# Kernel tuning notes

Hardware: AMD Instinct MI355X
Metric: run time of the kernel (lower is better)

## Reference

```python
"""Hybrid bidirectional encoder trunk: DEPTH layers of parallel head-group token mixing
(differential attention | LongNet dilated sliding-window attention | 2-D neighbourhood attention)
followed by a gated conv-MLP, every sub-layer adaLN-modulated by a per-sequence vector c.

Inputs:  x (BATCH, SEQ, D_MODEL) float32, c (BATCH, D_MODEL) float32, plus per-layer parameters.
Output:  (BATCH, SEQ, D_MODEL) float32.
"""
import math
import jax, jax.numpy as jnp
from jax import lax
import numpy as np

D_MODEL = 1024
BATCH = 2
SEQ = 16384
DEPTH = 2

HEAD_DIM = 64
MIX_WIDTH = D_MODEL
N_HEADS_TOTAL = MIX_WIDTH // HEAD_DIM
N_HEADS_DIFF = N_HEADS_TOTAL // 4
N_HEADS_DIL = (N_HEADS_TOTAL - N_HEADS_DIFF) // 2
N_HEADS_NA = N_HEADS_TOTAL - N_HEADS_DIFF - N_HEADS_DIL
DIFF_QK_DIM = HEAD_DIM // 2
DIL_PATTERNS = ((128, 1), (512, 4), (2048, 16))
GRID_W = 64
NA_KH = 8
NA_KW = 16
D_FF = 2816
CONV_W = 3
ROPE_THETA = 10000.0
Q_BLOCK = 128
EPS = 1e-6
NEG = -1e30


def rms_norm(x, g):
    xf = x.astype(jnp.float32)
    y = xf * lax.rsqrt(jnp.mean(xf * xf, axis=-1, keepdims=True) + EPS)
    return y.astype(x.dtype) * g


def rope(x, pos):
    half = x.shape[-1] // 2
    inv = ROPE_THETA ** (-jnp.arange(half, dtype=jnp.float32) / half)
    ang = pos[..., None] * inv
    cos, sin = jnp.cos(ang), jnp.sin(ang)
    x1 = x[..., :half].astype(jnp.float32)
    x2 = x[..., half:].astype(jnp.float32)
    return jnp.concatenate([x1 * cos - x2 * sin, x2 * cos + x1 * sin], axis=-1).astype(x.dtype)


def diff_attention(q, k, v, diff_lambda, subln_g, layer_idx):
    B, H, S, _, DQK = q.shape
    DH = v.shape[-1]
    lam_init = 0.8 - 0.6 * math.exp(-0.3 * layer_idx)
    lq1, lk1, lq2, lk2 = diff_lambda[0], diff_lambda[1], diff_lambda[2], diff_lambda[3]
    lam = (jnp.exp(jnp.sum(lq1 * lk1).astype(jnp.float32))
           - jnp.exp(jnp.sum(lq2 * lk2).astype(jnp.float32)) + lam_init)
    scale = DQK ** -0.5
    n_blk = S // Q_BLOCK
    qb = q.reshape(B, H, n_blk, Q_BLOCK, 2, DQK).transpose(2, 0, 1, 3, 4, 5)

    def block(qi):
        s = jnp.einsum('bhqmd,bhkmd->bhmqk', qi, k).astype(jnp.float32) * scale
        p = jax.nn.softmax(s, axis=-1)
        a = p[:, :, 0] - lam * p[:, :, 1]
        return jnp.einsum('bhqk,bhkd->bhqd', a.astype(v.dtype), v)

    o = lax.map(block, qb)
    o = o.transpose(1, 2, 0, 3, 4).reshape(B, H, S, DH)
    return rms_norm(o, subln_g) * (1.0 - lam_init)


def banded_window_attention(q, k, v, r):
    lead = q.shape[:-2]
    L, DH = q.shape[-2:]
    n = -(-L // r)
    padl = [(0, 0)] * len(lead)
    qb = jnp.pad(q, padl + [(0, n * r - L), (0, 0)]).reshape(*lead, n, r, DH)

    def key_blocks(t):
        tp = jnp.pad(t, padl + [(r, (n + 1) * r - L), (0, 0)]).reshape(*lead, n + 2, r, DH)
        return jnp.concatenate([tp[..., :-2, :, :], tp[..., 1:-1, :, :], tp[..., 2:, :, :]], axis=-2)

    kb, vb = key_blocks(k), key_blocks(v)
    qi = jnp.arange(r)[:, None]
    kj = jnp.arange(3 * r)[None, :]
    key_pos = jnp.arange(n)[:, None, None] * r - r + kj
    mask = (kj >= qi) & (kj <= qi + 2 * r) & (key_pos >= 0) & (key_pos < L)
    s = jnp.einsum('...nqd,...nkd->...nqk', qb, kb).astype(jnp.float32) * (DH ** -0.5)
    s = jnp.where(mask, s, NEG)
    m = jnp.max(s, axis=-1, keepdims=True)
    p = jnp.exp(s - m)
    den = jnp.sum(p, axis=-1)
    o = jnp.einsum('...nqk,...nkd->...nqd', (p / den[..., None]).astype(v.dtype), vb)
    lse = m[..., 0] + jnp.log(den)
    return o.reshape(*lead, n * r, DH)[..., :L, :], lse.reshape(*lead, n * r)[..., :L]


def dilated_attention(q, k, v):
    B, H, S, DH = q.shape
    outs, lses = [], []
    for window, dil in DIL_PATTERNS:
        r = window // (2 * dil)
        L = S // dil

        def split(t):
            return t.reshape(B, H, L, dil, DH).transpose(0, 1, 3, 2, 4)

        o, lse = banded_window_attention(split(q), split(k), split(v), r)
        outs.append(o.transpose(0, 1, 3, 2, 4).reshape(B, H, S, DH))
        lses.append(lse.transpose(0, 1, 3, 2).reshape(B, H, S))
    w = jax.nn.softmax(jnp.stack(lses, axis=0), axis=0)
    out = jnp.sum(w[..., None] * jnp.stack(outs, axis=0).astype(jnp.float32), axis=0)
    return out.astype(q.dtype)


def neighborhood_attention(q, k, v, rpb):
    B, H, S, DH = q.shape
    rows = S // GRID_W
    kh = min(NA_KH, rows)
    kw = NA_KW
    qg = q.reshape(B, H, rows, GRID_W, DH)
    kg = k.reshape(B, H, rows, GRID_W, DH)
    vg = v.reshape(B, H, rows, GRID_W, DH)
    r = jnp.arange(rows)
    row_start = jnp.clip(r - kh // 2, 0, rows - kh)
    key_rows = row_start[:, None] + jnp.arange(kh)[None, :]
    kr = kg[:, :, key_rows]
    vr = vg[:, :, key_rows]
    col = jnp.arange(GRID_W)
    col_start = jnp.clip(col - kw // 2, 0, GRID_W - kw)
    col_mask = (col[None, :] >= col_start[:, None]) & (col[None, :] < col_start[:, None] + kw)
    dr = key_rows - r[:, None] + (NA_KH - 1)
    dc = jnp.clip(col[None, :] - col[:, None], -(kw - 1), kw - 1) + (NA_KW - 1)
    bias = rpb[:, dr[:, None, :, None], dc[None, :, None, :]]
    s = jnp.einsum('bhrqd,bhrjkd->bhrqjk', qg, kr).astype(jnp.float32) * (DH ** -0.5)
    s = s + bias[None].astype(jnp.float32)
    s = jnp.where(col_mask[:, None, :], s, NEG)
    p = jax.nn.softmax(s.reshape(B, H, rows, GRID_W, kh * GRID_W), axis=-1)
    o = jnp.einsum('bhrqn,bhrnd->bhrqd', p.astype(v.dtype), vr.reshape(B, H, rows, kh * GRID_W, DH))
    return o.reshape(B, H, S, DH)


def hybrid_mixer(h, w_in, diff_lambda, diff_subln, na_rpb, w_out, layer_idx):
    B, S, _ = h.shape
    proj = h @ w_in
    wa, wb, wc = N_HEADS_DIFF * HEAD_DIM, N_HEADS_DIL * HEAD_DIM, N_HEADS_NA * HEAD_DIM
    offs = np.cumsum([wa, wa, wa, wb, wb, wb, wc, wc, wc])[:-1].tolist()
    qa, ka, va, qb, kb, vb, qc, kc, vc = jnp.split(proj, offs, axis=-1)
    pos = jnp.arange(S, dtype=jnp.float32)

    def heads(t, n_h):
        return t.reshape(B, S, n_h, HEAD_DIM).transpose(0, 2, 1, 3)

    def diff_heads(t):
        return t.reshape(B, S, N_HEADS_DIFF, 2, DIFF_QK_DIM).transpose(0, 2, 1, 3, 4)

    def merge(o):
        return o.transpose(0, 2, 1, 3).reshape(B, S, -1)

    o_a = diff_attention(rope(diff_heads(qa), pos[:, None]), rope(diff_heads(ka), pos[:, None]),
                         heads(va, N_HEADS_DIFF), diff_lambda, diff_subln, layer_idx)
    o_b = dilated_attention(rope(heads(qb, N_HEADS_DIL), pos), rope(heads(kb, N_HEADS_DIL), pos),
                            heads(vb, N_HEADS_DIL))
    o_c = neighborhood_attention(heads(qc, N_HEADS_NA), heads(kc, N_HEADS_NA), heads(vc, N_HEADS_NA), na_rpb)
    o = jnp.concatenate([merge(o_a), merge(o_b), merge(o_c)], axis=-1)
    return o @ w_out


def conv_glu_ffn(h, w_up, conv_w, conv_b, w_down):
    S = h.shape[1]
    g, u = jnp.split(h @ w_up, 2, axis=-1)
    pad = CONV_W // 2
    gp = jnp.pad(g, ((0, 0), (pad, pad), (0, 0)))
    gc = conv_b
    for j in range(CONV_W):
        gc = gc + gp[:, j:j + S] * conv_w[j]
    return (jax.nn.silu(gc) * u) @ w_down


def setup_inputs(seed: int = 0) -> dict:
    key = jax.random.key(seed)
    ks = jax.random.split(key, 16)
    D = D_MODEL

    def nrm(k, shape, s):
        return jax.random.normal(k, shape, jnp.float32) * s

    return {
        "x": nrm(ks[0], (BATCH, SEQ, D), 1.0),
        "c": nrm(ks[1], (BATCH, D), 1.0),
        "w_ada": nrm(ks[2], (DEPTH, D, 6 * D), 0.5 * D ** -0.5),
        "b_ada": nrm(ks[3], (DEPTH, 6 * D), 0.02),
        "g_attn": 1.0 + nrm(ks[4], (DEPTH, D), 0.02),
        "w_in": nrm(ks[5], (DEPTH, D, 3 * MIX_WIDTH), D ** -0.5),
        "diff_lambda": nrm(ks[6], (DEPTH, 4, DIFF_QK_DIM), 0.1),
        "diff_subln": 1.0 + nrm(ks[7], (DEPTH, HEAD_DIM), 0.02),
        "na_rpb": nrm(ks[8], (DEPTH, N_HEADS_NA, 2 * NA_KH - 1, 2 * NA_KW - 1), 0.1),
        "w_out": nrm(ks[9], (DEPTH, MIX_WIDTH, D), MIX_WIDTH ** -0.5),
        "g_ffn": 1.0 + nrm(ks[10], (DEPTH, D), 0.02),
        "w_up": nrm(ks[11], (DEPTH, D, 2 * D_FF), D ** -0.5),
        "conv_w": nrm(ks[12], (DEPTH, CONV_W, D_FF), CONV_W ** -0.5),
        "conv_b": nrm(ks[13], (DEPTH, D_FF), 0.02),
        "w_down": nrm(ks[14], (DEPTH, D_FF, D), D_FF ** -0.5),
        "g_final": 1.0 + nrm(ks[15], (D,), 0.02),
    }


def reference(x, c, w_ada, b_ada, g_attn, w_in, diff_lambda, diff_subln, na_rpb, w_out,
              g_ffn, w_up, conv_w, conv_b, w_down, g_final):
    for l in range(DEPTH):
        mod = jax.nn.silu(c) @ w_ada[l] + b_ada[l]
        sh_a, sc_a, gt_a, sh_f, sc_f, gt_f = [m[:, None, :] for m in jnp.split(mod, 6, axis=-1)]
        h = rms_norm(x, g_attn[l]) * (1.0 + sc_a) + sh_a
        x = x + gt_a * hybrid_mixer(h, w_in[l], diff_lambda[l], diff_subln[l], na_rpb[l], w_out[l], l)
        h = rms_norm(x, g_ffn[l]) * (1.0 + sc_f) + sh_f
        x = x + gt_f * conv_glu_ffn(h, w_up[l], conv_w[l], conv_b[l], w_down[l])
    return rms_norm(x, g_final)
```

## Files before the change

kernel.hip:

```cpp
#include <hip/hip_runtime.h>
#include <hip/hip_cooperative_groups.h>
#include <cstdio>
#include <cstring>
namespace cg = cooperative_groups;

#ifndef COOP
#define COOP 1
#endif

#define DI __device__ __forceinline__
#define LAS __attribute__((address_space(3)))
typedef unsigned short u16;
using bf16x8 = __attribute__((ext_vector_type(8))) short;
using s16x4  = __attribute__((ext_vector_type(4))) short;
using f32x16 = __attribute__((ext_vector_type(16))) float;
using f32x4  = __attribute__((ext_vector_type(4))) float;
typedef __bf16 bf2_t __attribute__((ext_vector_type(2)));
typedef float f2_t __attribute__((ext_vector_type(2)));
#define MFMA32(a, b, c) __builtin_amdgcn_mfma_f32_32x32x16_bf16((a), (b), (c), 0, 0, 0)

constexpr int S = 16384, NTOK = 32768, DFF = 2816, NPROJ = 3072;
constexpr int NTHR = 512, NWAVE = 8;
constexpr float LOG2E = 1.4426950408889634f;
constexpr float QSCALE_DIFF = 0.25503486164919736f;
// ... 176 lines not shown
#pragma unroll
    for (int i = 0; i < 4; ++i) v[i] = xr[lane + i * 64];
    float ss = 0.f;
#pragma unroll
    for (int i = 0; i < 4; ++i) ss += v[i].x * v[i].x + v[i].y * v[i].y + v[i].z * v[i].z + v[i].w * v[i].w;
    ss = wave_sum(ss);
    const float inv = rsqrtf(ss * (1.f / 1024.f) + 1e-6f);
#pragma unroll
    for (int i = 0; i < 4; ++i) {
      const int col = (lane + i * 64) * 4;
      const float4 g4 = *(const float4*)(g + col);
      if (MODE == 0) {
        const float4 sc4 = *(const float4*)(modl + b * 6144 + sc_off + col);
        const float4 sh4 = *(const float4*)(modl + b * 6144 + sh_off + col);
        float y0 = v[i].x * inv * g4.x * (1.f + sc4.x) + sh4.x;
        float y1 = v[i].y * inv * g4.y * (1.f + sc4.y) + sh4.y;
        float y2 = v[i].z * inv * g4.z * (1.f + sc4.z) + sh4.z;
        float y3 = v[i].w * inv * g4.w * (1.f + sc4.w) + sh4.w;
        *(uint2*)(hout + (size_t)row * 1024 + col) = make_uint2(pack2(y0, y1), pack2(y2, y3));
      } else {
        float4 y; y.x = v[i].x * inv * g4.x; y.y = v[i].y * inv * g4.y; y.z = v[i].z * inv * g4.z; y.w = v[i].w * inv * g4.w;
        *(float4*)(fout + (size_t)row * 1024 + col) = y;
      }
    }
  }
}

namespace pg8 {
constexpr int BM = 256, BK = 64, HALF = 128, HTB = HALF * BK * 2, NXCD = 8, WGM = 8;
DI int lds_byte(int r, int c) { const int st = (r >> 4) * 2 + (c >> 5), rr = r & 15, cc = c & 31, ob = rr * 64 + cc * 2; return st * 1024 + (ob ^ (((ob >> 9) & 1) << 5)); }
DI void stage_rc(int b, int& R, int& C) { const int st = b / 1024, sb = b % 1024, swz = sb ^ (((sb >> 9) & 1) << 5); R = (st >> 1) * 16 + swz / 64; C = (st & 1) * 32 + (swz % 64) / 2; }
struct Unit { int pm, pn; };
struct StaticOrder {
  int nM, nN, nwg, G, c;
  DI void init(int nM_, int nN_, int G_, int c_) { nM = nM_; nN = nN_; nwg = nM * nN; G = G_; c = c_; }
  DI bool next(int i, Unit& u) const {
    const long L = (long)i * G + c; if (L >= nwg) return false;
    int wgid = (int)L; { const int q = nwg / NXCD, r = nwg % NXCD, xcd = wgid % NXCD, off = wgid / NXCD; wgid = (xcd < r ? xcd * (q + 1) : r * (q + 1) + (xcd - r) * q) + off; }
    const int nig = WGM * nN, gid = wgid / nig, fm = gid * WGM, gsz = (nM - fm) < WGM ? (nM - fm) : WGM;
    u.pm = fm + ((wgid % nig) % gsz); u.pn = (wgid % nig) / gsz; return true;
  }
};
struct AMapPlain { static constexpr int HALF_ROWS = 128; static DI int row(int R) { return R; } static DI long tile_row0(int pm) { return (long)pm * 256; } };
struct AMapHalo  { static constexpr int HALF_ROWS = 124; static DI int row(int R) { return 62 * (R >> 6) + (R & 63); } static DI long tile_row0(int pm) { const int b = pm / 67, ti = pm % 67; return (long)b * S + 248 * ti - 1; } };

template <class AMap, class Epi>
DI void gemm_phase(LAS unsigned char* lds, const u16* Aptr, const u16* Btptr, int K, const StaticOrder& SO, const Epi& E) {
  const int tid = otid(), wid = __builtin_amdgcn_readfirstlane(tid >> 6), lane = tid & 63, wr = wid >> 2, wc = wid & 3, fr = lane & 15, fq = lane >> 4;
  const int nt = K / BK;
  unsigned voffA[2], voffB[2];
#pragma unroll
  for (int i = 0; i < 2; ++i) { int R, C; stage_rc(tid * 16 + i * 8192, R, C);
    voffA[i] = (unsigned)(AMap::row(R) * K + C) * 2u; voffB[i] = (unsigned)(R * K + C) * 2u; }
  const size_t kstep = (size_t)(BK * 2);
  const size_t hstepA = (size_t)AMap::HALF_ROWS * K * 2, hstepB = (size_t)HALF * K * 2;
  const size_t tstepB = 2 * hstepB;
  const size_t rowB = (size_t)K * 2;
  const unsigned ldsw = (unsigned)wid * 1024u;
  const int aoff = lds_byte(wr * 64 + fr, fq * 8), boff = lds_byte(wc * 32 + fr, fq * 8);
#define PG8_SA(b, h) (((b) * 2 + (h)) * HTB)
#define PG8_SB(b, h) ((4 + (b) * 2 + (h)) * HTB)
#define PG8_STAGE(bufoff, gbase, voff) do { _Pragma("unroll") for (int _i = 0; _i < 2; ++_i) \
        __builtin_amdgcn_global_load_lds((const unsigned*)((const char*)(gbase) + (voff)[_i]), (LAS unsigned*)(lds + (bufoff) + ldsw + _i * 8192), 16, 0, 0); } while (0)
#define PG8_LDA(dst, b, h) do { _Pragma("unroll") for (int m = 0; m < 4; ++m) _Pragma("unroll") for (int k = 0; k < 2; ++k) dst[m][k] = *(const LAS bf16x8*)(lds + PG8_SA(b, h) + aoff + m * 2048 + k * 1024); } while (0)
#define PG8_LDB(dst, b, h) do { _Pragma("unroll") for (int n = 0; n < 2; ++n) _Pragma("unroll") for (int k = 0; k < 2; ++k) dst[n][k] = *(const LAS bf16x8*)(lds + PG8_SB(b, h) + boff + n * 2048 + k * 1024); } while (0)
#define PG8_MMA(ai, bj, At, Bt) do { __builtin_amdgcn_s_setprio(1); _Pragma("unroll") for (int m = 0; m < 4; ++m) _Pragma("unroll") for (int n = 0; n < 2; ++n) _Pragma("unroll") for (int k = 0; k < 2; ++k) \
        acc[ai][bj][m][n] = __builtin_amdgcn_mfma_f32_16x16x32_bf16(Bt[n][k], At[m][k], acc[ai][bj][m][n], 0, 0, 0); __builtin_amdgcn_s_setprio(0); } while (0)
#define PG8_WAIT_V(n) asm volatile("s_waitcnt vmcnt(" #n ")" ::: "memory")
#define PG8_WAIT_L(n) asm volatile("s_waitcnt lgkmcnt(" #n ")" ::: "memory")
#define PG8_BAR __builtin_amdgcn_s_barrier()
#define PG8_SCHED __builtin_amdgcn_sched_barrier(0)
  Unit cur, nxt; int ui = 0;
  if (!SO.next(0, cur)) return;
  f32x4 acc[2][2][4][2];
#pragma unroll
  for (int a = 0; a < 2; ++a)
#pragma unroll
    for (int b = 0; b < 2; ++b)
#pragma unroll
      for (int m = 0; m < 4; ++m)
#pragma unroll
        for (int n = 0; n < 2; ++n) acc[a][b][m][n] = (f32x4){0.f, 0.f, 0.f, 0.f};
  bf16x8 At[4][2], B0[2][2], B1[2][2];
  const char* cA = (const char*)Aptr + AMap::tile_row0(cur.pm) * (long)rowB; const char* cB = (const char*)Btptr + (size_t)cur.pn * tstepB;
  PG8_STAGE(PG8_SB(0, 0), cB, voffB); PG8_STAGE(PG8_SA(0, 0), cA, voffA); PG8_STAGE(PG8_SB(0, 1), cB + hstepB, voffB); PG8_STAGE(PG8_SA(0, 1), cA + hstepA, voffA);
  if (wr == 1) PG8_BAR;
  PG8_WAIT_V(4); PG8_BAR;
  PG8_STAGE(PG8_SB(1, 0), cB + kstep, voffB); PG8_STAGE(PG8_SA(1, 0), cA + kstep, voffA); PG8_STAGE(PG8_SB(1, 1), cB + hstepB + kstep, voffB);
  PG8_WAIT_V(6); PG8_BAR;
  for (;;) {
    const bool has_next = SO.next(ui + 1, nxt);
    const char* nA = has_next ? (const char*)Aptr + AMap::tile_row0(nxt.pm) * (long)rowB : cA; const char* nB = has_next ? (const char*)Btptr + (size_t)nxt.pn * tstepB : cB;
    for (int t = 0; t < nt; t += 2) {
      const bool last = (t == nt - 2);
      const char* a1 = cA + (size_t)(t + 1) * kstep;
      const char* a2 = last ? nA : cA + (size_t)(t + 2) * kstep; const char* b2 = last ? nB : cB + (size_t)(t + 2) * kstep;
      const char* a3 = a2 + kstep; const char* b3 = b2 + kstep;
      PG8_LDB(B0, 0, 0); PG8_SCHED; PG8_LDA(At, 0, 0); PG8_STAGE(PG8_SA(1, 1), a1 + hstepA, voffA);
      PG8_WAIT_L(8); PG8_BAR; PG8_WAIT_L(0); PG8_MMA(0, 0, At, B0); PG8_BAR; PG8_SCHED;
      PG8_LDB(B1, 0, 1); PG8_STAGE(PG8_SB(0, 0), b2, voffB);
      PG8_BAR; PG8_WAIT_L(0); PG8_MMA(0, 1, At, B1); PG8_BAR;
      PG8_LDA(At, 0, 1); PG8_STAGE(PG8_SA(0, 0), a2, voffA);
      PG8_BAR; PG8_WAIT_L(0); PG8_MMA(1, 0, At, B0); PG8_BAR; PG8_SCHED;
      PG8_STAGE(PG8_SB(0, 1), b2 + hstepB, voffB);
      PG8_WAIT_V(6); PG8_BAR; PG8_MMA(1, 1, At, B1); PG8_BAR;
      PG8_LDB(B0, 1, 0); PG8_SCHED; PG8_LDA(At, 1, 0); PG8_STAGE(PG8_SA(0, 1), a2 + hstepA, voffA);
      PG8_WAIT_L(8); PG8_BAR; PG8_WAIT_L(0); PG8_MMA(0, 0, At, B0); PG8_BAR; PG8_SCHED;
      PG8_LDB(B1, 1, 1); PG8_STAGE(PG8_SB(1, 0), b3, voffB);
      PG8_BAR; PG8_WAIT_L(0); PG8_MMA(0, 1, At, B1); PG8_BAR;
      PG8_LDA(At, 1, 1); PG8_STAGE(PG8_SA(1, 0), a3, voffA);
      PG8_BAR; PG8_WAIT_L(0); PG8_MMA(1, 0, At, B0); PG8_BAR; PG8_SCHED;
      PG8_STAGE(PG8_SB(1, 1), b3 + hstepB, voffB);
      PG8_WAIT_V(6); PG8_BAR; PG8_MMA(1, 1, At, B1); PG8_BAR;
    }
    E(acc, cur, wr, wc, fr, fq);
    if (!has_next) break;
#pragma unroll
    for (int a = 0; a < 2; ++a)
#pragma unroll
      for (int b = 0; b < 2; ++b)
#pragma unroll
        for (int m = 0; m < 4; ++m)
#pragma unroll
          for (int n = 0; n < 2; ++n) acc[a][b][m][n] = (f32x4){0.f, 0.f, 0.f, 0.f};
    cur = nxt; cA = nA; cB = nB; ++ui;
  }
  PG8_WAIT_V(0);
  if (wr == 0) PG8_BAR;
  PG8_BAR;
#undef PG8_SA
#undef PG8_SB
#undef PG8_STAGE
#undef PG8_LDA
#undef PG8_LDB
#undef PG8_MMA
#undef PG8_WAIT_V
#undef PG8_WAIT_L
#undef PG8_BAR
#undef PG8_SCHED
}
}

DI void sincos_big(float ang, float& sn, float& cs) {
  const float c_hi = 1.591549367e-01f, c_lo = 6.420638243e-09f;
  const float rh = ang * c_hi;
  const float e = __builtin_fmaf(ang, c_hi, -rh);
  const float fr = rh - floorf(rh);
  const float rev = fr + (e + ang * c_lo);
  sn = __builtin_amdgcn_sinf(rev);
  cs = __builtin_amdgcn_cosf(rev);
}

struct EpiProj {
  u16* proj;
  DI void operator()(const f32x4 (&acc)[2][2][4][2], const pg8::Unit& u, int wr, int wc, int fr, int fq) const {
    const f32x4 i16 = *(const f32x4*)(ROPE_INV16 + 4 * fq);
    const f32x4 i32v = *(const f32x4*)(ROPE_INV32 + 16 * (wc & 1) + 4 * fq);
#pragma unroll
    for (int bj = 0; bj < 2; ++bj) {
      const int gcol0 = u.pn * 256 + bj * 128 + wc * 32;
      int mode; float scale = 1.f;
      if (gcol0 < 256) { mode = 1; scale = QSCALE_DIFF; }
      else if (gcol0 < 512) { mode = 1; }
      else if (gcol0 < 768) { mode = 0; }
      else if (gcol0 < 1152) { mode = 2; scale = QSCALE_64; }
      else if (gcol0 < 1536) { mode = 2; }
      else if (gcol0 < 1920) { mode = 0; }
      else if (gcol0 < 2304) { mode = 0; scale = QSCALE_64; }
      else { mode = 0; }
      f32x4 invv;
#pragma unroll
      for (int e = 0; e < 4; ++e) invv[e] = (mode == 1) ? i16[e] : i32v[e];
      int c1, c2;
      if (mode == 2) { const int hb = gcol0 & ~63, g = wc & 1; c1 = hb + 16 * g + 4 * fq; c2 = c1 + 32; }
      else { c1 = gcol0 + 4 * fq; c2 = c1 + 16; }
#pragma unroll
      for (int ai = 0; ai < 2; ++ai)
#pragma unroll
        for (int m = 0; m < 4; ++m) {
          const int row = u.pm * 256 + ai * 128 + wr * 64 + m * 16 + fr;
          f32x4 x1 = acc[ai][bj][m][0], x2 = acc[ai][bj][m][1];
          if (mode != 0) {
            const float pos = (float)(row & (S - 1));
#pragma unroll
            for (int e = 0; e < 4; ++e) {
              const float ang = __fmul_rn(pos, invv[e]);
              float sn, cs; sincos_big(ang, sn, cs);
              const float y1 = x1[e] * cs - x2[e] * sn, y2 = x2[e] * cs + x1[e] * sn;
              x1[e] = y1; x2[e] = y2;
            }
          }
          u16* dp = proj + (size_t)row * NPROJ;
          *(uint2*)(dp + c1) = make_uint2(pack2(x1[0] * scale, x1[1] * scale), pack2(x1[2] * scale, x1[3] * scale));
          *(uint2*)(dp + c2) = make_uint2(pack2(x2[0] * scale, x2[1] * scale), pack2(x2[2] * scale, x2[3] * scale));
        }
    }
  }
};

struct EpiResid {
  const float* xold; float* xnew; const float* gate;
  DI void operator()(const f32x4 (&acc)[2][2][4][2], const pg8::Unit& u, int wr, int wc, int fr, int fq) const {
    const int b = (u.pm * 256) >> 14;
    const int col0 = u.pn * 256 + wc * 32 + 4 * fq;
    f32x4 gv[2][2];
#pragma unroll
    for (int bj = 0; bj < 2; ++bj)
#pragma unroll
      for (int n = 0; n < 2; ++n) gv[bj][n] = *(const f32x4*)(gate + b * 6144 + col0 + bj * 128 + n * 16);
#pragma unroll
    for (int ai = 0; ai < 2; ++ai)
#pragma unroll
      for (int m = 0; m < 4; ++m) {
        const size_t off = (size_t)(u.pm * 256 + ai * 128 + wr * 64 + m * 16 + fr) * 1024 + col0;
        f32x4 xo[2][2];
#pragma unroll
        for (int bj = 0; bj < 2; ++bj)
#pragma unroll
          for (int n = 0; n < 2; ++n) xo[bj][n] = *(const f32x4*)(xold + off + bj * 128 + n * 16);
#pragma unroll
        for (int bj = 0; bj < 2; ++bj)
#pragma unroll
          for (int n = 0; n < 2; ++n) *(f32x4*)(xnew + off + bj * 128 + n * 16) = xo[bj][n] + gv[bj][n] * acc[ai][bj][m][n];
        asm volatile("" ::: "memory");
      }
  }
};

DI float dpp_ror1(float v)  { return __builtin_bit_cast(float, __builtin_amdgcn_update_dpp(0, __builtin_bit_cast(int, v), 0x121, 0xf, 0xf, false)); }
DI float dpp_ror15(float v) { return __builtin_bit_cast(float, __builtin_amdgcn_update_dpp(0, __builtin_bit_cast(int, v), 0x12F, 0xf, 0xf, false)); }
struct EpiUp {
  u16* act; const float* cw; const float* cb;
  DI void operator()(const f32x4 (&acc)[2][2][4][2], const pg8::Unit& u, int wr, int wc, int fr, int fq) const {
    const int b = u.pm / 67, ti = u.pm % 67;
#pragma unroll
    for (int n = 0; n < 2; ++n) {
      const int col = u.pn * 128 + wc * 32 + n * 16 + 4 * fq;
      const f32x4 w0 = *(const f32x4*)(cw + col), w1 = *(const f32x4*)(cw + DFF + col), w2 = *(const f32x4*)(cw + 2 * DFF + col), bb = *(const f32x4*)(cb + col);
#pragma unroll
      for (int ai = 0; ai < 2; ++ai) {
        const int tokb = 248 * ti - 1 + 62 * (2 * ai + wr);
        f32x4 g[4];
#pragma unroll
        for (int m = 0; m < 4; ++m) {
          const int tok = tokb + 16 * m + fr;
          const bool ok = (tok >= 0) && (tok < S);
#pragma unroll
          for (int e = 0; e < 4; ++e) g[m][e] = ok ? acc[ai][0][m][n][e] : 0.f;
        }
#pragma unroll
        for (int m = 0; m < 4; ++m) {
          const int q = 16 * m + fr, tok = tokb + q;
          f32x4 r;
#pragma unroll
          for (int e = 0; e < 4; ++e) {
            const float srcm = (fr == 15 && m > 0) ? g[m > 0 ? m - 1 : 0][e] : g[m][e];
            const float srcp = (fr == 0 && m < 3) ? g[m < 3 ? m + 1 : 3][e] : g[m][e];
            const float gm = dpp_ror1(srcm), gp = dpp_ror15(srcp);
            const float cv = bb[e] + w0[e] * gm + w1[e] * g[m][e] + w2[e] * gp;
            r[e] = cv * __builtin_amdgcn_rcpf(1.f + exp2_hw(-LOG2E * cv)) * acc[ai][1][m][n][e];
          }
          if (q >= 1 && q <= 62 && tok < S)
            *(uint2*)(act + (size_t)(b * S + tok) * DFF + col) = make_uint2(pack2(r[0], r[1]), pack2(r[2], r[3]));
        }
      }
    }
  }
};

constexpr int VROW = 96;
constexpr int VT_WAVE = 64 * VROW;
DI bf16x8 v_frag_tr(const u16* Vb, int kb0, int mb, int sp, int lane) {
  const int i16 = lane & 15, q = i16 >> 2, pp = i16 & 3, blk = (lane >> 4) & 1, hh = lane >> 5;
  const u16* a0 = Vb + (kb0 + 16 * sp + 4 * hh + q) * VROW + (mb * 2 + blk) * 16 + 4 * pp;
  const s16x4 lo = __builtin_amdgcn_ds_read_tr16_b64_v4i16((LAS s16x4*)a0);
  const s16x4 hi = __builtin_amdgcn_ds_read_tr16_b64_v4i16((LAS s16x4*)(a0 + 8 * VROW));
  return __builtin_shufflevector(lo, hi, 0, 1, 2, 3, 4, 5, 6, 7);
}

DI void local_softmax_step(float (&sv)[2][16], float& m_run, float& l_run, f32x16 (&O)[2], bf16x8 (&pk)[2][2]) {
  float tmax = NEGBIG;
#pragma unroll
  for (int h2 = 0; h2 < 2; ++h2)
#pragma unroll
    for (int i = 0; i < 16; ++i) tmax = fmaxf(tmax, sv[h2][i]);
  tmax = fmaxf(tmax, __shfl_xor(tmax, 32));
  const float m_new = fmaxf(m_run, tmax);
  if (__builtin_amdgcn_ballot_w64(m_new > m_run) != 0ull) {
    const float alpha = exp2_hw(m_run - m_new);
    m_run = m_new; l_run *= alpha;
#pragma unroll
    for (int mb = 0; mb < 2; ++mb)
#pragma unroll
      for (int i = 0; i < 16; ++i) O[mb][i] *= alpha;
  }
#pragma unroll
  for (int h2 = 0; h2 < 2; ++h2)
#pragma unroll
    for (int sp = 0; sp < 2; ++sp) {
      unsigned q4[4];
#pragma unroll
      for (int q = 0; q < 4; ++q) {
        const float s0 = sv[h2][8 * sp + 2 * q], s1 = sv[h2][8 * sp + 2 * q + 1];
        const float p0 = (s0 > -1e29f) ? exp2_hw(s0 - m_run) : 0.f, p1 = (s1 > -1e29f) ? exp2_hw(s1 - m_run) : 0.f;
        l_run += p0; l_run += p1;
        q4[q] = pack2(p0, p1);
      }
      pk[h2][sp] = __builtin_bit_cast(bf16x8, make_uint4(q4[0], q4[1], q4[2], q4[3]));
    }
}
DI void local_store_out(const f32x16 (&O)[2], float l_run, u16* op, int hh) {
  const float l = l_run + __shfl_xor(l_run, 32);
  const float il = 1.f / l;
#pragma unroll
  for (int mb = 0; mb < 2; ++mb)
#pragma unroll
    for (int g = 0; g < 4; ++g) {
      const int d = mb * 32 + 8 * g + 4 * hh;
      *(uint2*)(op + d) = make_uint2(pack2(O[mb][4 * g] * il, O[mb][4 * g + 1] * il), pack2(O[mb][4 * g + 2] * il, O[mb][4 * g + 3] * il));
    }
}

constexpr int KS_STRIDE = 72;
constexpr int KS_BUF = 64 * KS_STRIDE, VS_BUF = 64 * VROW;
DI void swin_attn_item(KP p, int item, u16* sm) {
  const int tid = otid(), lane = tid & 63, w = __builtin_amdgcn_readfirstlane(tid >> 6), r = lane & 31, hh = lane >> 5;
  u16* Ks = sm; u16* Vs = sm + 2 * KS_BUF;
  const int bhp = item >> 6, sub = item & 63;
  const int pat = bhp % 3, bh = bhp / 3, head = bh % 6, b = bh / 6;
  const int sh = 2 * pat, L = S >> sh;
  const int cls = sub >> (6 - sh), pb = sub & ((64 >> sh) - 1);
  const int P = pb * 256;
  const int qp = P + 32 * w + r, tq = cls + (qp << sh);
  const u16* prow = p.proj + (size_t)b * S * NPROJ;
  bf16x8 qf[4];
#pragma unroll
  for (int s = 0; s < 4; ++s) qf[s] = *(const bf16x8*)(prow + (size_t)tq * NPROJ + 768 + head * 64 + s * 16 + 8 * hh);
  f32x16 O[2];
#pragma unroll
  for (int mb = 0; mb < 2; ++mb)
#pragma unroll
    for (int i = 0; i < 16; ++i) O[mb][i] = 0.f;
  float m_run = NEGBIG, l_run = 0.f;
  uint4 kr, vr;
  const int key0 = tid >> 3, ch = tid & 7;
  const u16* kg = prow + 1152 + head * 64 + ch * 8;
  auto gload = [&](int j) __attribute__((always_inline)) {
    int kp = P - 64 + 64 * j + key0; kp = kp < 0 ? 0 : (kp > L - 1 ? L - 1 : kp);
    const u16* src = kg + (size_t)(cls + (kp << sh)) * NPROJ;
    kr = *(const uint4*)src; vr = *(const uint4*)(src + 384);
  };
  auto lstore = [&](int buf) __attribute__((always_inline)) {
    *(uint4*)(Ks + buf * KS_BUF + key0 * KS_STRIDE + ch * 8) = kr;
    *(uint4*)(Vs + buf * VS_BUF + key0 * VROW + ch * 8) = vr;
  };
  gload(0); lstore(0);
  __syncthreads();
  const int jlo = w >> 1;
#pragma unroll 1
  for (int j = 0; j < 6; ++j) {
    const int buf = j & 1;
    if (j + 1 < 6) gload(j + 1);
    if (j >= jlo && j <= jlo + 2) {
      f32x16 Sc[2];
#pragma unroll
      for (int i = 0; i < 16; ++i) { Sc[0][i] = 0.f; Sc[1][i] = 0.f; }
#pragma unroll
      for (int s = 0; s < 4; ++s)
#pragma unroll
        for (int h2 = 0; h2 < 2; ++h2) {
          const bf16x8 kf = *(const bf16x8*)(Ks + buf * KS_BUF + (h2 * 32 + r) * KS_STRIDE + s * 16 + 8 * hh);
          Sc[h2] = MFMA32(kf, qf[s], Sc[h2]);
        }
      const int dbase = (64 * j - 32 * w) + 4 * hh - r;
      const int kbase = P - 64 + 64 * j + 4 * hh;
      float sv[2][16];
#pragma unroll
      for (int h2 = 0; h2 < 2; ++h2)
#pragma unroll
        for (int i = 0; i < 16; ++i) {
          const int c = h2 * 32 + (i & 3) + 8 * (i >> 2);
          const bool valid = ((unsigned)(dbase + c) <= 128u) && ((unsigned)(kbase + c) < (unsigned)L);
          sv[h2][i] = valid ? Sc[h2][i] : NEGBIG;
        }
      bf16x8 pk[2][2];
      local_softmax_step(sv, m_run, l_run, O, pk);
#pragma unroll
      for (int h2 = 0; h2 < 2; ++h2)
#pragma unroll
        for (int sp = 0; sp < 2; ++sp)
#pragma unroll
          for (int mb = 0; mb < 2; ++mb) {
            const bf16x8 vf = v_frag_tr(Vs + buf * VS_BUF, h2 * 32, mb, sp, lane);
            O[mb] = MFMA32(vf, pk[h2][sp], O[mb]);
          }
    }
    if (j + 1 < 6) lstore(buf ^ 1);
    __syncthreads();
  }
  const size_t orow = (size_t)pat * NTOK + (size_t)b * S + tq;
  const float l = l_run + __shfl_xor(l_run, 32);
  if (hh == 0) p.lse[orow * 6 + head] = m_run + __log2f(l);
  local_store_out(O, l_run, p.odil + orow * 384 + head * 64, hh);
}

DI void combine_dil(KP p) {
  const int tid = otid();
  for (int tc = blockIdx.x; tc < 256; tc += gridDim.x) {
#pragma unroll 1
    for (int idx = tid; idx < 128 * 48; idx += NTHR) {
      const int tok = tc * 128 + idx / 48, c8 = idx % 48, head = c8 >> 3;
      float ls[3], wgt[3];
#pragma unroll
      for (int q = 0; q < 3; ++q) ls[q] = p.lse[((size_t)q * NTOK + tok) * 6 + head];
      const float mx = fmaxf(ls[0], fmaxf(ls[1], ls[2]));
      float sum = 0.f;
#pragma unroll
      for (int q = 0; q < 3; ++q) { wgt[q] = exp2_hw(ls[q] - mx); sum += wgt[q]; }
      const float isum = 1.f / sum;
      float acc[8];
#pragma unroll
      for (int e = 0; e < 8; ++e) acc[e] = 0.f;
#pragma unroll
      for (int q = 0; q < 3; ++q) {
        const uint4 v = *(const uint4*)(p.odil + ((size_t)q * NTOK + tok) * 384 + c8 * 8);
        const float wq = wgt[q] * isum;
        acc[0] += wq * bflo(v.x); acc[1] += wq * bfhi(v.x); acc[2] += wq * bflo(v.y); acc[3] += wq * bfhi(v.y);
        acc[4] += wq * bflo(v.z); acc[5] += wq * bfhi(v.z); acc[6] += wq * bflo(v.w); acc[7] += wq * bfhi(v.w);
      }
      *(uint4*)(p.o + (size_t)tok * 1024 + 256 + c8 * 8) = make_uint4(pack2(acc[0], acc[1]), pack2(acc[2], acc[3]), pack2(acc[4], acc[5]), pack2(acc[6], acc[7]));
    }
  }
}

constexpr int RPB_PAD = 48, RPB_LDS = 15 * 31 + 2 * RPB_PAD;
DI void na_attn_item(KP p, int layer, int item, u16* sm) {
  const int tid = otid(), lane = tid & 63, w = __builtin_amdgcn_readfirstlane(tid >> 6), r = lane & 31, hh = lane >> 5;
  u16* Ks = sm; u16* Vs = sm + 2 * KS_BUF;
  const int b = item / (6 * 64), rem = item % (6 * 64), head = rem / 64, g = rem % 64;
  const int rr = 4 * g + (w >> 1), half = w & 1;
  const int tq = rr * 64 + half * 32 + r, qc = half * 32 + r;
  auto rstart = [](int x) { int v = x - 4; return v < 0 ? 0 : (v > 248 ? 248 : v); };
  const int my_rs = rstart(rr), rs_lo = rstart(4 * g), rs_hi = rstart(4 * g + 3) + 7;
  const u16* prow = p.proj + (size_t)b * S * NPROJ;
  const float* rpb = p.na_rpb + ((size_t)layer * 6 + head) * 15 * 31;
  bf16x8 qf[4];
#pragma unroll
  for (int s = 0; s < 4; ++s) qf[s] = *(const bf16x8*)(prow + (size_t)tq * NPROJ + 1920 + head * 64 + s * 16 + 8 * hh);
  int cs = qc - 8; cs = cs < 0 ? 0 : (cs > 48 ? 48 : cs);
  float* rtab = (float*)(sm + 2 * KS_BUF + 2 * VS_BUF);
  for (int i = tid; i < RPB_LDS; i += NTHR) { const int j = i - RPB_PAD; rtab[i] = (j >= 0 && j < 15 * 31) ? rpb[j] * LOG2E : 0.f; }
  const int vbase = 4 * hh - cs;
  f32x16 O[2];
#pragma unroll
  for (int mb = 0; mb < 2; ++mb)
#pragma unroll
    for (int i = 0; i < 16; ++i) O[mb][i] = 0.f;
  float m_run = NEGBIG, l_run = 0.f;
  uint4 kr, vr;
  const int key0 = tid >> 3, ch = tid & 7;
  const u16* kg = prow + (size_t)key0 * NPROJ + 2304 + head * 64 + ch * 8;
  auto gload = [&](int krow) __attribute__((always_inline)) {
    const u16* src = kg + (size_t)(krow * 64) * NPROJ;
    kr = *(const uint4*)src; vr = *(const uint4*)(src + 384);
  };
  auto lstore = [&](int buf) __attribute__((always_inline)) {
    *(uint4*)(Ks + buf * KS_BUF + key0 * KS_STRIDE + ch * 8) = kr;
    *(uint4*)(Vs + buf * VS_BUF + key0 * VROW + ch * 8) = vr;
  };
  gload(rs_lo); lstore(0);
  __syncthreads();
  for (int krow = rs_lo; krow <= rs_hi; ++krow) {
    const int buf = (krow - rs_lo) & 1;
    if (krow + 1 <= rs_hi) gload(krow + 1);
    if (krow >= my_rs && krow < my_rs + 8) {
      f32x16 Sc[2];
#pragma unroll
      for (int i = 0; i < 16; ++i) { Sc[0][i] = 0.f; Sc[1][i] = 0.f; }
#pragma unroll
      for (int s = 0; s < 4; ++s)
#pragma unroll
        for (int h2 = 0; h2 < 2; ++h2) {
          const bf16x8 kf = *(const bf16x8*)(Ks + buf * KS_BUF + (h2 * 32 + r) * KS_STRIDE + s * 16 + 8 * hh);
          Sc[h2] = MFMA32(kf, qf[s], Sc[h2]);
        }
      const float* rowp = rtab + RPB_PAD + (krow - rr + 7) * 31 + 15 + 4 * hh - qc;
      float sv[2][16];
#pragma unroll
      for (int h2 = 0; h2 < 2; ++h2)
#pragma unroll
        for (int i = 0; i < 16; ++i) {
          const int c = h2 * 32 + (i & 3) + 8 * (i >> 2);
          const bool valid = (unsigned)(vbase + c) < 16u;
          sv[h2][i] = valid ? (Sc[h2][i] + rowp[c]) : NEGBIG;
        }
      bf16x8 pk[2][2];
      local_softmax_step(sv, m_run, l_run, O, pk);
#pragma unroll
      for (int h2 = 0; h2 < 2; ++h2)
#pragma unroll
        for (int sp = 0; sp < 2; ++sp)
#pragma unroll
          for (int mb = 0; mb < 2; ++mb) {
            const bf16x8 vf = v_frag_tr(Vs + buf * VS_BUF, h2 * 32, mb, sp, lane);
            O[mb] = MFMA32(vf, pk[h2][sp], O[mb]);
          }
    }
    if (krow + 1 <= rs_hi) lstore(buf ^ 1);
    __syncthreads();
  }
  local_store_out(O, l_run, p.o + (size_t)(b * S + tq) * 1024 + 640 + head * 64, hh);
}

DI void kmax_item(KP p, int layer, int kidx) {
  const int tid = otid(); const int gid = kidx * NTHR + tid;
  const int row = gid >> 2, head = gid & 3, b = row >> 14;
  const uint4* kp = (const uint4*)(p.proj + (size_t)row * NPROJ + 256 + head * 64);
  float n0 = 0.f, n1 = 0.f;
#pragma unroll
  for (int c = 0; c < 8; ++c) {
    const uint4 v = kp[c];
    const unsigned e[4] = {v.x, v.y, v.z, v.w};
    float s = 0.f;
#pragma unroll
    for (int q = 0; q < 4; ++q) { const float a = bflo(e[q]), bq = bfhi(e[q]); s += a * a + bq * bq; }
    if (c >= 4) n1 += s; else n0 += s;
  }
#pragma unroll
  for (int o = 4; o <= 32; o <<= 1) { n0 = fmaxf(n0, __shfl_xor(n0, o)); n1 = fmaxf(n1, __shfl_xor(n1, o)); }
  if ((tid & 63) < 4) {
    unsigned* km = p.kmax + layer * 16 + (b * 4 + head) * 2;
    atomicMax(km, __float_as_uint(n0)); atomicMax(km + 1, __float_as_uint(n1));
  }
}

DI void phase_local(KP p, int layer, u16* sm) {
  constexpr int N_DIL = 2304, N_NA = 768, N_KM = 256;
  for (int it = blockIdx.x; it < N_DIL + N_NA + N_KM; it += gridDim.x) {
    __syncthreads();
    if (it < N_DIL) swin_attn_item(p, it, sm);
    else if (it < N_DIL + N_NA) na_attn_item(p, layer, it - N_DIL, sm);
    else kmax_item(p, layer, it - N_DIL - N_NA);
  }
}

DI void phase_diff(KP p, int layer, u16* sm) {
  combine_dil(p);
  const int tid = otid(), lane = tid & 63, w = __builtin_amdgcn_readfirstlane(tid >> 6), r = lane & 31, hh = lane >> 5;
  u16* Ks = sm; u16* Vs = sm + 2 * KS_BUF;
  float lam;
  {
    const float* dl = p.diff_lambda + layer * 128;
    float a = 0.f, c2 = 0.f;
    if (lane < 32) { a = dl[lane] * dl[32 + lane]; c2 = dl[64 + lane] * dl[96 + lane]; }
    a = wave_sum(a); c2 = wave_sum(c2);
    lam = __expf(a) - __expf(c2) + p.lam_init[layer];
  }
  const float lam_init = p.lam_init[layer];
  const float* sg = p.diff_subln + layer * 64;
  for (int it = blockIdx.x; it < 512; it += gridDim.x) {
    const int bh = it >> 6, qb = it & 63, b = bh >> 2, head = bh & 3;
    const u16* prow = p.proj + (size_t)b * S * NPROJ;
    const int tq = qb * 256 + w * 32 + r;
    bf16x8 qf[2][2];
    float qn[2];
#pragma unroll
    for (int m = 0; m < 2; ++m) {
      qn[m] = 0.f;
#pragma unroll
      for (int s = 0; s < 2; ++s) {
        qf[m][s] = *(const bf16x8*)(prow + (size_t)tq * NPROJ + head * 64 + m * 32 + s * 16 + 8 * hh);
#pragma unroll
        for (int j = 0; j < 8; ++j) { const float v = bf2f((u16)qf[m][s][j]); qn[m] += v * v; }
      }
      qn[m] += __shfl_xor(qn[m], 32);
    }
    float mbnd[2];
#pragma unroll
    for (int m = 0; m < 2; ++m) {
      const float km = __uint_as_float(p.kmax[layer * 16 + bh * 2 + m]);
      mbnd[m] = fmaxf(sqrtf(qn[m] * km) - 100.f, 0.f);
    }
    const bool noshift = __builtin_amdgcn_ballot_w64(mbnd[0] == 0.f && mbnd[1] == 0.f) == ~0ull;
    f32x16 O[2][2];
#pragma unroll
    for (int m = 0; m < 2; ++m)
#pragma unroll
      for (int mb = 0; mb < 2; ++mb)
#pragma unroll
        for (int i = 0; i < 16; ++i) O[m][mb][i] = 0.f;
    float lsum[2] = {0.f, 0.f};
    uint4 kr, vr, kr2, vr2, kr3, vr3;
    const int key0 = tid >> 3, ch = tid & 7;
    const u16* kg = prow + (size_t)key0 * NPROJ + 256 + head * 64 + ch * 8;
    auto gload = [&](int kt, uint4& kd, uint4& vd) __attribute__((always_inline)) {
      const u16* src = kg + (size_t)((kt & 255) * 64) * NPROJ;
      kd = *(const uint4*)src; vd = *(const uint4*)(src + 256);
    };
    auto lstore = [&](int buf) __attribute__((always_inline)) {
      *(uint4*)(Ks + buf * KS_BUF + key0 * KS_STRIDE + ch * 8) = kr;
      *(uint4*)(Vs + buf * VS_BUF + key0 * VROW + ch * 8) = vr;
    };
    gload(0, kr, vr); lstore(0);
    gload(1, kr, vr); gload(2, kr2, vr2);
    __syncthreads();
    if (noshift) {
    for (int kt = 0; kt < 256; ++kt) {
      const int buf = kt & 1;
      gload(kt + 3, kr3, vr3);
#pragma unroll
      for (int sub = 0; sub < 2; ++sub) {
#pragma unroll
        for (int m = 0; m < 2; ++m) {
          f32x16 Sc;
#pragma unroll
          for (int i = 0; i < 16; ++i) Sc[i] = 0.f;
#pragma unroll
          for (int s = 0; s < 2; ++s) {
            const bf16x8 kf = *(const bf16x8*)(Ks + buf * KS_BUF + (sub * 32 + r) * KS_STRIDE + m * 32 + s * 16 + 8 * hh);
            Sc = MFMA32(kf, qf[m][s], Sc);
          }
          bf16x8 pk[2];
#pragma unroll
          for (int sp = 0; sp < 2; ++sp) {
            unsigned q4[4];
#pragma unroll
            for (int q = 0; q < 4; ++q) {
              const float p0 = exp2_hw(Sc[8 * sp + 2 * q]), p1 = exp2_hw(Sc[8 * sp + 2 * q + 1]);
              lsum[m] += p0; lsum[m] += p1;
              q4[q] = pack2(p0, p1);
            }
            pk[sp] = __builtin_bit_cast(bf16x8, make_uint4(q4[0], q4[1], q4[2], q4[3]));
          }
#pragma unroll
          for (int sp = 0; sp < 2; ++sp)
#pragma unroll
            for (int mb = 0; mb < 2; ++mb) {
              const bf16x8 vf = v_frag_tr(Vs + buf * VS_BUF, sub * 32, mb, sp, lane);
              O[m][mb] = MFMA32(vf, pk[sp], O[m][mb]);
            }
        }
        __builtin_amdgcn_sched_barrier(0);
      }
      lstore(buf ^ 1);
      kr = kr2; vr = vr2; kr2 = kr3; vr2 = vr3;
      __syncthreads();
    }
    } else {
    for (int kt = 0; kt < 256; ++kt) {
      const int buf = kt & 1;
      gload(kt + 3, kr3, vr3);
#pragma unroll
      for (int sub = 0; sub < 2; ++sub) {
#pragma unroll
        for (int m = 0; m < 2; ++m) {
          f32x16 Sc;
#pragma unroll
          for (int i = 0; i < 16; ++i) Sc[i] = 0.f;
#pragma unroll
          for (int s = 0; s < 2; ++s) {
            const bf16x8 kf = *(const bf16x8*)(Ks + buf * KS_BUF + (sub * 32 + r) * KS_STRIDE + m * 32 + s * 16 + 8 * hh);
            Sc = MFMA32(kf, qf[m][s], Sc);
          }
          bf16x8 pk[2];
#pragma unroll
          for (int sp = 0; sp < 2; ++sp) {
            unsigned q4[4];
#pragma unroll
            for (int q = 0; q < 4; ++q) {
              const float p0 = exp2_hw(Sc[8 * sp + 2 * q] - mbnd[m]), p1 = exp2_hw(Sc[8 * sp + 2 * q + 1] - mbnd[m]);
              lsum[m] += p0; lsum[m] += p1;
              q4[q] = pack2(p0, p1);
            }
            pk[sp] = __builtin_bit_cast(bf16x8, make_uint4(q4[0], q4[1], q4[2], q4[3]));
          }
#pragma unroll
          for (int sp = 0; sp < 2; ++sp)
#pragma unroll
            for (int mb = 0; mb < 2; ++mb) {
              const bf16x8 vf = v_frag_tr(Vs + buf * VS_BUF, sub * 32, mb, sp, lane);
              O[m][mb] = MFMA32(vf, pk[sp], O[m][mb]);
            }
        }
        __builtin_amdgcn_sched_barrier(0);
      }
      lstore(buf ^ 1);
      kr = kr2; vr = vr2; kr2 = kr3; vr2 = vr3;
      __syncthreads();
    }
    }
    const float l0 = lsum[0] + __shfl_xor(lsum[0], 32);
    const float l1 = lsum[1] + __shfl_xor(lsum[1], 32);
    const float i0 = 1.f / l0, i1 = lam / l1;
    float ss = 0.f;
#pragma unroll
    for (int mb = 0; mb < 2; ++mb)
#pragma unroll
      for (int i = 0; i < 16; ++i) { const float v = O[0][mb][i] * i0 - O[1][mb][i] * i1; O[0][mb][i] = v; ss += v * v; }
    ss += __shfl_xor(ss, 32);
    const float inv = rsqrtf(ss * (1.f / 64.f) + 1e-6f) * (1.f - lam_init);
    u16* op = p.o + (size_t)(b * S + tq) * 1024 + head * 64;
#pragma unroll
    for (int mb = 0; mb < 2; ++mb)
#pragma unroll
      for (int g = 0; g < 4; ++g) {
        const int d = mb * 32 + 8 * g + 4 * hh;
        const float4 g4 = *(const float4*)(sg + d);
        *(uint2*)(op + d) = make_uint2(pack2(O[0][mb][4 * g] * inv * g4.x, O[0][mb][4 * g + 1] * inv * g4.y),
                                       pack2(O[0][mb][4 * g + 2] * inv * g4.z, O[0][mb][4 * g + 3] * inv * g4.w));
      }
  }
}

DI void phase_proj(KP p, int layer, LAS unsigned char* lds) {
  pg8::StaticOrder so; so.init(128, 12, gridDim.x, blockIdx.x);
  EpiProj e; e.proj = p.proj;
  pg8::gemm_phase<pg8::AMapPlain>(lds, p.h, p.wt_in + (size_t)layer * 3072 * 1024, 1024, so, e);
}
DI void phase_resid(const u16* A, int K, const u16* Bt, const float* xold, float* xnew, const float* gate, LAS unsigned char* lds) {
  pg8::StaticOrder so; so.init(128, 4, gridDim.x, blockIdx.x);
  EpiResid e; e.xold = xold; e.xnew = xnew; e.gate = gate;
  pg8::gemm_phase<pg8::AMapPlain>(lds, A, Bt, K, so, e);
}
DI void phase_up(KP p, int layer, LAS unsigned char* lds) {
  pg8::StaticOrder so; so.init(134, 22, gridDim.x, blockIdx.x);
  EpiUp e; e.act = p.act; e.cw = p.conv_w + (size_t)layer * 3 * DFF; e.cb = p.conv_b + (size_t)layer * DFF;
  pg8::gemm_phase<pg8::AMapHalo>(lds, p.h, p.wt_up + (size_t)layer * 5632 * 1024, 1024, so, e);
}

constexpr int N_PHASES = 18;

DI void run_phase(KP p, int ph, unsigned char* smraw) {
  u16* sm = (u16*)smraw;
  LAS unsigned char* lds = (LAS unsigned char*)smraw;
  if (ph == 0) { phase_prep(p, (float*)smraw); return; }
  if (ph == 17) { phase_norm<1>(p.out, p.g_final, nullptr, 0, 0, nullptr, p.out); return; }
  const int layer = (ph - 1) >> 3, sub = (ph - 1) & 7;
  const float* modl = p.mod + layer * 2 * 6144;
  const float* xcur = (layer == 0) ? p.x : p.out;
  switch (sub) {
    case 0: phase_norm<0>(xcur, p.g_attn + layer * 1024, modl, 0, 1024, p.h, nullptr); break;
    case 1: phase_proj(p, layer, lds); break;
    case 2: phase_local(p, layer, sm); break;
    case 3: phase_diff(p, layer, sm); break;
    case 4: phase_resid(p.o, 1024, p.wt_out + (size_t)layer * 1024 * 1024, xcur, p.out, modl + 2048, lds); break;
    case 5: phase_norm<0>(p.out, p.g_ffn + layer * 1024, modl, 3072, 4096, p.h, nullptr); break;
    case 6: phase_up(p, layer, lds); break;
    case 7: phase_resid(p.act, DFF, p.wt_down + (size_t)layer * 1024 * DFF, p.out, p.out, modl + 5120, lds); break;
  }
}

__global__ void __launch_bounds__(NTHR, 2) mega_kernel(Params p) {
  __shared__ __attribute__((aligned(16))) unsigned char smraw[LDS_BYTES];
#if COOP
  __shared__ uint4 xb_words;
  cg::grid_group grid = cg::this_grid();
  u16* sm = (u16*)smraw;
  LAS unsigned char* lds = (LAS unsigned char*)smraw;
  if (threadIdx.x == 0) xb_words = make_uint4(0u, 0u, 0u, 0u);
  __syncthreads();
  const XcdBarrier xb = xcd_barrier_post(kp_fresh()->bar, (volatile LAS unsigned*)&xb_words);
  phase_prep(*kp_fresh(), (float*)smraw);
  grid.sync();
#pragma unroll 1
  for (int layer = 0; layer < 2; ++layer) {
    { KP q = *kp_fresh(); phase_norm<0>((layer == 0) ? q.x : q.out, q.g_attn + layer * 1024, q.mod + layer * 2 * 6144, 0, 1024, q.h, nullptr); } xcd_barrier(xb);
    phase_proj(*kp_fresh(), layer, lds); xcd_barrier(xb);
    phase_local(*kp_fresh(), layer, sm); xcd_barrier(xb);
    phase_diff(*kp_fresh(), layer, sm); xcd_barrier(xb);
    { KP q = *kp_fresh(); phase_resid(q.o, 1024, q.wt_out + (size_t)layer * 1024 * 1024, (layer == 0) ? q.x : q.out, q.out, q.mod + layer * 2 * 6144 + 2048, lds); } xcd_barrier(xb);
    { KP q = *kp_fresh(); phase_norm<0>(q.out, q.g_ffn + layer * 1024, q.mod + layer * 2 * 6144, 3072, 4096, q.h, nullptr); } xcd_barrier(xb);
    phase_up(*kp_fresh(), layer, lds); xcd_barrier(xb);
    { KP q = *kp_fresh(); phase_resid(q.act, DFF, q.wt_down + (size_t)layer * 1024 * DFF, q.out, q.out, q.mod + layer * 2 * 6144 + 5120, lds); } xcd_barrier(xb);
  }
  { KP q = *kp_fresh(); phase_norm<1>(q.out, q.g_final, nullptr, 0, 0, nullptr, q.out); }
#else
  { KP q = *kp_fresh(); for (int ph = q.ph_lo; ph < q.ph_hi; ++ph) run_phase(q, ph, smraw); }
#endif
}

extern "C" void kernel_launch(void* const* d_in, const int* in_sizes, int n_in, void* d_out, int out_size, void* d_ws, size_t ws_size, hipStream_t stream) {
  (void)in_sizes; (void)n_in; (void)out_size;
  Params p;
  memset(&p, 0, sizeof(p));
  p.x = (const float*)d_in[0]; p.c = (const float*)d_in[1]; p.w_ada = (const float*)d_in[2]; p.b_ada = (const float*)d_in[3];
  p.g_attn = (const float*)d_in[4]; p.w_in = (const float*)d_in[5]; p.diff_lambda = (const float*)d_in[6]; p.diff_subln = (const float*)d_in[7];
  p.na_rpb = (const float*)d_in[8]; p.w_out = (const float*)d_in[9]; p.g_ffn = (const float*)d_in[10]; p.w_up = (const float*)d_in[11];
  p.conv_w = (const float*)d_in[12]; p.conv_b = (const float*)d_in[13]; p.w_down = (const float*)d_in[14]; p.g_final = (const float*)d_in[15];
  p.out = (float*)d_out;
  char* ws = (char*)d_ws; size_t off = 0;
  auto take = [&](size_t bytes) { char* q = ws + off; off += (bytes + 255) & ~(size_t)255; return q; };
  p.wt_in = (u16*)take((size_t)2 * 3072 * 1024 * 2);
  p.wt_out = (u16*)take((size_t)2 * 1024 * 1024 * 2);
  p.wt_up = (u16*)take((size_t)2 * 5632 * 1024 * 2);
  p.wt_down = (u16*)take((size_t)2 * 1024 * 2816 * 2);
  p.mod = (float*)take((size_t)2 * 2 * 6144 * 4);
  p.kmax = (unsigned*)take(256);
  p.bar = (unsigned*)take((size_t)XCD_BAR_WORDS * 4);
  (void)take(4096);
  p.h = (u16*)take((size_t)NTOK * 1024 * 2);
  p.o = (u16*)take((size_t)NTOK * 1024 * 2);
  p.proj = (u16*)take((size_t)NTOK * NPROJ * 2);
  p.odil = (u16*)take((size_t)3 * NTOK * 384 * 2);
  p.lse = (float*)take((size_t)3 * NTOK * 6 * 4);
  p.act = p.proj;
  if (off > ws_size) { fprintf(stderr, "workspace too small: need %zu have %zu\n", off, ws_size); return; }
  p.lam_init[0] = 0.2f; p.lam_init[1] = 0.35550906759096934f;
  static int grid_blocks = 0;
  if (!grid_blocks) {
    int dev = 0, cus = 0, per_cu = 0;
    (void)hipGetDevice(&dev);
    (void)hipDeviceGetAttribute(&cus, hipDeviceAttributeMultiprocessorCount, dev);
    (void)hipOccupancyMaxActiveBlocksPerMultiprocessor(&per_cu, mega_kernel, NTHR, 0);
    if (per_cu > 1) per_cu = 1;
    if (per_cu < 1) per_cu = 1;
    grid_blocks = cus * per_cu;
  }
#if COOP
  p.ph_lo = 0; p.ph_hi = N_PHASES;
  (void)hipMemsetAsync(p.bar, 0, (size_t)XCD_BAR_WORDS * 4, stream);
  void* args[] = {&p};
  hipError_t e = hipLaunchCooperativeKernel((void*)mega_kernel, dim3(grid_blocks), dim3(NTHR), args, 0, stream);
  if (e != hipSuccess) fprintf(stderr, "cooperative launch failed: %s (grid %d)\n", hipGetErrorString(e), grid_blocks);
#else
  for (int ph = 0; ph < N_PHASES; ++ph) {
    p.ph_lo = ph; p.ph_hi = ph + 1;
    hipLaunchKernelGGL(mega_kernel, dim3(grid_blocks), dim3(NTHR), 0, stream, p);
  }
#endif
}
```

Baseline: 4.995 ms.

## Prefetch all dilated-window K/V up front and deepen neighbourhood K/V prefetch

The sliding-window attention now issues all six K/V tile loads into registers at the start and fully unrolls the loop, storing each to LDS in turn. The neighbourhood attention keeps a three-row-deep register prefetch queue with clamped row indices instead of one row ahead. The softmax drops its per-element mask check by initialising the running max to a finite value, so masked scores underflow to zero in exp2. LDS is switched to dynamic shared memory with the barrier word placed after the buffer. The aim is to hide global load latency, at the cost of more registers and possible occupancy or spill pressure.

```diff
diff --git a/kernel.hip b/kernel.hip
--- a/kernel.hip
+++ b/kernel.hip
@@ -502,7 +502,7 @@
 #pragma unroll
       for (int q = 0; q < 4; ++q) {
         const float s0 = sv[h2][8 * sp + 2 * q], s1 = sv[h2][8 * sp + 2 * q + 1];
-        const float p0 = (s0 > -1e29f) ? exp2_hw(s0 - m_run) : 0.f, p1 = (s1 > -1e29f) ? exp2_hw(s1 - m_run) : 0.f;
+        const float p0 = exp2_hw(s0 - m_run), p1 = exp2_hw(s1 - m_run);
         l_run += p0; l_run += p1;
         q4[q] = pack2(p0, p1);
       }
@@ -541,26 +541,26 @@
   for (int mb = 0; mb < 2; ++mb)
 #pragma unroll
     for (int i = 0; i < 16; ++i) O[mb][i] = 0.f;
-  float m_run = NEGBIG, l_run = 0.f;
-  uint4 kr, vr;
+  float m_run = -1e20f, l_run = 0.f;
   const int key0 = tid >> 3, ch = tid & 7;
   const u16* kg = prow + 1152 + head * 64 + ch * 8;
-  auto gload = [&](int j) __attribute__((always_inline)) {
+  auto gk = [&](int j) __attribute__((always_inline)) -> const u16* {
     int kp = P - 64 + 64 * j + key0; kp = kp < 0 ? 0 : (kp > L - 1 ? L - 1 : kp);
-    const u16* src = kg + (size_t)(cls + (kp << sh)) * NPROJ;
-    kr = *(const uint4*)src; vr = *(const uint4*)(src + 384);
+    return kg + (size_t)(cls + (kp << sh)) * NPROJ;
   };
-  auto lstore = [&](int buf) __attribute__((always_inline)) {
+  const uint4 k0 = *(const uint4*)gk(0), v0 = *(const uint4*)(gk(0) + 384), k1 = *(const uint4*)gk(1), v1 = *(const uint4*)(gk(1) + 384);
+  const uint4 k2 = *(const uint4*)gk(2), v2 = *(const uint4*)(gk(2) + 384), k3 = *(const uint4*)gk(3), v3 = *(const uint4*)(gk(3) + 384);
+  const uint4 k4 = *(const uint4*)gk(4), v4 = *(const uint4*)(gk(4) + 384), k5 = *(const uint4*)gk(5), v5 = *(const uint4*)(gk(5) + 384);
+  auto lstore = [&](int buf, const uint4& kr, const uint4& vr) __attribute__((always_inline)) {
     *(uint4*)(Ks + buf * KS_BUF + key0 * KS_STRIDE + ch * 8) = kr;
     *(uint4*)(Vs + buf * VS_BUF + key0 * VROW + ch * 8) = vr;
   };
-  gload(0); lstore(0);
+  lstore(0, k0, v0);
   __syncthreads();
   const int jlo = w >> 1;
-#pragma unroll 1
+#pragma unroll
   for (int j = 0; j < 6; ++j) {
     const int buf = j & 1;
-    if (j + 1 < 6) gload(j + 1);
     if (j >= jlo && j <= jlo + 2) {
       f32x16 Sc[2];
 #pragma unroll
@@ -595,7 +595,11 @@
             O[mb] = MFMA32(vf, pk[h2][sp], O[mb]);
           }
     }
-    if (j + 1 < 6) lstore(buf ^ 1);
+    if (j == 0) lstore(1, k1, v1);
+    if (j == 1) lstore(0, k2, v2);
+    if (j == 2) lstore(1, k3, v3);
+    if (j == 3) lstore(0, k4, v4);
+    if (j == 4) lstore(1, k5, v5);
     __syncthreads();
   }
   const size_t orow = (size_t)pat * NTOK + (size_t)b * S + tq;
@@ -656,23 +660,24 @@
   for (int mb = 0; mb < 2; ++mb)
 #pragma unroll
     for (int i = 0; i < 16; ++i) O[mb][i] = 0.f;
-  float m_run = NEGBIG, l_run = 0.f;
-  uint4 kr, vr;
+  float m_run = -1e20f, l_run = 0.f;
+  uint4 kr, vr, kr2, vr2, kr3, vr3;
   const int key0 = tid >> 3, ch = tid & 7;
   const u16* kg = prow + (size_t)key0 * NPROJ + 2304 + head * 64 + ch * 8;
-  auto gload = [&](int krow) __attribute__((always_inline)) {
-    const u16* src = kg + (size_t)(krow * 64) * NPROJ;
-    kr = *(const uint4*)src; vr = *(const uint4*)(src + 384);
+  auto gload = [&](int krow, uint4& kd, uint4& vd) __attribute__((always_inline)) {
+    const u16* src = kg + (size_t)((krow > 255 ? 255 : krow) * 64) * NPROJ;
+    kd = *(const uint4*)src; vd = *(const uint4*)(src + 384);
   };
   auto lstore = [&](int buf) __attribute__((always_inline)) {
     *(uint4*)(Ks + buf * KS_BUF + key0 * KS_STRIDE + ch * 8) = kr;
     *(uint4*)(Vs + buf * VS_BUF + key0 * VROW + ch * 8) = vr;
   };
-  gload(rs_lo); lstore(0);
+  gload(rs_lo, kr, vr); lstore(0);
+  gload(rs_lo + 1, kr, vr); gload(rs_lo + 2, kr2, vr2);
   __syncthreads();
   for (int krow = rs_lo; krow <= rs_hi; ++krow) {
     const int buf = (krow - rs_lo) & 1;
-    if (krow + 1 <= rs_hi) gload(krow + 1);
+    gload(krow + 3, kr3, vr3);
     if (krow >= my_rs && krow < my_rs + 8) {
       f32x16 Sc[2];
 #pragma unroll
@@ -706,7 +711,8 @@
             O[mb] = MFMA32(vf, pk[h2][sp], O[mb]);
           }
     }
-    if (krow + 1 <= rs_hi) lstore(buf ^ 1);
+    lstore(buf ^ 1);
+    kr = kr2; vr = vr2; kr2 = kr3; vr2 = vr3;
     __syncthreads();
   }
   local_store_out(O, l_run, p.o + (size_t)(b * S + tq) * 1024 + 640 + head * 64, hh);
@@ -951,15 +957,14 @@
 }
 
 __global__ void __launch_bounds__(NTHR, 2) mega_kernel(Params p) {
-  __shared__ __attribute__((aligned(16))) unsigned char smraw[LDS_BYTES];
+  extern __shared__ __attribute__((aligned(16))) unsigned char smraw[];
 #if COOP
-  __shared__ uint4 xb_words;
   cg::grid_group grid = cg::this_grid();
   u16* sm = (u16*)smraw;
   LAS unsigned char* lds = (LAS unsigned char*)smraw;
-  if (threadIdx.x == 0) xb_words = make_uint4(0u, 0u, 0u, 0u);
+  if (threadIdx.x == 0) *(uint4*)(smraw + LDS_BYTES) = make_uint4(0u, 0u, 0u, 0u);
   __syncthreads();
-  const XcdBarrier xb = xcd_barrier_post(kp_fresh()->bar, (volatile LAS unsigned*)&xb_words);
+  const XcdBarrier xb = xcd_barrier_post(kp_fresh()->bar, (volatile LAS unsigned*)(smraw + LDS_BYTES));
   phase_prep(*kp_fresh(), (float*)smraw);
   grid.sync();
 #pragma unroll 1
@@ -1011,7 +1016,8 @@
     int dev = 0, cus = 0, per_cu = 0;
     (void)hipGetDevice(&dev);
     (void)hipDeviceGetAttribute(&cus, hipDeviceAttributeMultiprocessorCount, dev);
-    (void)hipOccupancyMaxActiveBlocksPerMultiprocessor(&per_cu, mega_kernel, NTHR, 0);
+    (void)hipFuncSetAttribute((const void*)mega_kernel, hipFuncAttributeMaxDynamicSharedMemorySize, LDS_BYTES + 16);
+    (void)hipOccupancyMaxActiveBlocksPerMultiprocessor(&per_cu, mega_kernel, NTHR, LDS_BYTES + 16);
     if (per_cu > 1) per_cu = 1;
     if (per_cu < 1) per_cu = 1;
     grid_blocks = cus * per_cu;
@@ -1020,12 +1026,12 @@
   p.ph_lo = 0; p.ph_hi = N_PHASES;
   (void)hipMemsetAsync(p.bar, 0, (size_t)XCD_BAR_WORDS * 4, stream);
   void* args[] = {&p};
-  hipError_t e = hipLaunchCooperativeKernel((void*)mega_kernel, dim3(grid_blocks), dim3(NTHR), args, 0, stream);
+  hipError_t e = hipLaunchCooperativeKernel((void*)mega_kernel, dim3(grid_blocks), dim3(NTHR), args, LDS_BYTES + 16, stream);
   if (e != hipSuccess) fprintf(stderr, "cooperative launch failed: %s (grid %d)\n", hipGetErrorString(e), grid_blocks);
 #else
   for (int ph = 0; ph < N_PHASES; ++ph) {
     p.ph_lo = ph; p.ph_hi = ph + 1;
-    hipLaunchKernelGGL(mega_kernel, dim3(grid_blocks), dim3(NTHR), 0, stream, p);
+    hipLaunchKernelGGL(mega_kernel, dim3(grid_blocks), dim3(NTHR), LDS_BYTES + 16, stream, p);
   }
 #endif
 }
```

After: 4.795 ms. 1.04x faster.
